# Performance work log

Hardware: AMD Instinct MI355X
Metric: run time of the kernel (lower is better)

## Reference

```python
import math
import jax, jax.numpy as jnp
from jax import lax


D_MODEL = 1024
BATCH = 8
SEQ = 8192
DEPTH = 1
DEC_BATCH = 2
DEC_SEQ = 16384

A_HEADS = 4
A_QK_DIM = 64
A_V_DIM = 2 * A_QK_DIM
A_WIDTH = A_HEADS * A_V_DIM
A_ROPE_DIM = A_QK_DIM // 4
B_HEADS = 4
B_NOPE_DIM = 128
B_ROPE_DIM = 64
B_V_DIM = 128
B_WIDTH = B_HEADS * B_V_DIM
Q_LORA = 384
KV_LORA = 256
MIX_WIDTH = A_WIDTH + B_WIDTH
ROPE_THETA = 500000.0
NORM_EPS = 1e-6
Q_BLOCK = 128

IN_SPLIT = (2 * A_HEADS * A_QK_DIM,
            2 * A_HEADS * A_QK_DIM,
            A_WIDTH,
            A_WIDTH,
            Q_LORA,
            KV_LORA,
            B_ROPE_DIM,
            B_WIDTH)
IN_COLS = 2 * A_HEADS * A_QK_DIM * 2 + 2 * A_WIDTH + Q_LORA + KV_LORA + B_ROPE_DIM + B_WIDTH


def rmsnorm(x, g):
    xf = x.astype(jnp.float32)
    y = xf * lax.rsqrt(jnp.mean(xf * xf, axis=-1, keepdims=True) + NORM_EPS)
    return (y * g.astype(jnp.float32)).astype(x.dtype)


def split_cols(x, sizes):
    idx = []
    acc = 0
    for n in sizes[:-1]:
        acc += n
        idx.append(acc)
    return jnp.split(x, idx, axis=-1)


def rope_tables(seq, dim):
    inv_freq = jnp.float32(ROPE_THETA) ** (-jnp.arange(0, dim, 2, dtype=jnp.float32) / dim)
    ang = jnp.arange(seq, dtype=jnp.float32)[:, None] * inv_freq[None, :]
    return jnp.cos(ang), jnp.sin(ang)


def apply_rope(x, cos, sin):
    half = x.shape[-1] // 2
    x1, x2 = x[..., :half], x[..., half:]
    cos = cos.astype(x.dtype)
    sin = sin.astype(x.dtype)
    return jnp.concatenate([x1 * cos - x2 * sin, x2 * cos + x1 * sin], axis=-1)


def sweep_query_blocks(block_fn, queries):
    b, s = queries[0].shape[:2]
    nb = s // Q_BLOCK
    blocks = tuple(jnp.moveaxis(q.reshape((b, nb, Q_BLOCK) + q.shape[2:]), 1, 0) for q in queries)
    out = lax.map(lambda qb: block_fn(*qb), blocks)
    out = jnp.moveaxis(out, 0, 1)
    return out.reshape((b, s) + out.shape[3:])


def diff_attention(q1, q2, k1, k2, v, lam):
    scale = A_QK_DIM ** -0.5

    def block(q1b, q2b):
        s1 = jnp.einsum('bqhd,bkhd->bhqk', q1b, k1).astype(jnp.float32) * scale
        s2 = jnp.einsum('bqhd,bkhd->bhqk', q2b, k2).astype(jnp.float32) * scale
        w = jax.nn.softmax(s1, axis=-1) - lam * jax.nn.softmax(s2, axis=-1)
        return jnp.einsum('bhqk,bkhe->bqhe', w.astype(v.dtype), v)

    return sweep_query_blocks(block, (q1, q2))


def mla_attention(qn, qr, kn, kr, v):
    scale = (B_NOPE_DIM + B_ROPE_DIM) ** -0.5

    def block(qnb, qrb):
        s = (jnp.einsum('bqhd,bkhd->bhqk', qnb, kn)
             + jnp.einsum('bqhr,bkr->bhqk', qrb, kr)).astype(jnp.float32) * scale
        p = jax.nn.softmax(s, axis=-1)
        return jnp.einsum('bhqk,bkhe->bqhe', p.astype(v.dtype), v)

    return sweep_query_blocks(block, (qn, qr))


def encoder_layer(x, c, layer, w_ada, b_ada, g_pre, w_in, lambda_q1, lambda_k1, lambda_q2, lambda_k2,
                  g_subln, g_cq, w_uq, g_ckv, w_ukv, w_out, g_post):
    b, s, _ = x.shape
    lambda_init = 0.8 - 0.6 * math.exp(-0.3 * layer)

    mod = jax.nn.silu(c) @ w_ada + b_ada
    shift, scale, gate = jnp.split(mod, 3, axis=-1)
    h = rmsnorm(x, g_pre) * (1 + scale[:, None, :]) + shift[:, None, :]

    proj = h @ w_in
    aq, ak, av, ag, cq, ckv, kr, bg = split_cols(proj, IN_SPLIT)

    cos_a, sin_a = rope_tables(s, A_ROPE_DIM)
    cos_a4, sin_a4 = cos_a[:, None, None, :], sin_a[:, None, None, :]
    aq = aq.reshape(b, s, A_HEADS, 2, A_QK_DIM)
    ak = ak.reshape(b, s, A_HEADS, 2, A_QK_DIM)
    aq = jnp.concatenate([apply_rope(aq[..., :A_ROPE_DIM], cos_a4, sin_a4), aq[..., A_ROPE_DIM:]], axis=-1)
    ak = jnp.concatenate([apply_rope(ak[..., :A_ROPE_DIM], cos_a4, sin_a4), ak[..., A_ROPE_DIM:]], axis=-1)
    av = av.reshape(b, s, A_HEADS, A_V_DIM)
    lam = (jnp.exp(jnp.sum(lambda_q1.astype(jnp.float32) * lambda_k1.astype(jnp.float32)))
           - jnp.exp(jnp.sum(lambda_q2.astype(jnp.float32) * lambda_k2.astype(jnp.float32)))
           + lambda_init)
    oa = diff_attention(aq[..., 0, :], aq[..., 1, :], ak[..., 0, :], ak[..., 1, :], av, lam)
    oa = rmsnorm(oa, g_subln) * (1.0 - lambda_init)
    ya = oa.reshape(b, s, A_WIDTH) * jax.nn.silu(ag)

    cos_b, sin_b = rope_tables(s, B_ROPE_DIM)
    q = (rmsnorm(cq, g_cq) @ w_uq).reshape(b, s, B_HEADS, B_NOPE_DIM + B_ROPE_DIM)
    qn, qr = q[..., :B_NOPE_DIM], q[..., B_NOPE_DIM:]
    qr = apply_rope(qr, cos_b[:, None, :], sin_b[:, None, :])
    kv = (rmsnorm(ckv, g_ckv) @ w_ukv).reshape(b, s, B_HEADS, B_NOPE_DIM + B_V_DIM)
    kn, vb = kv[..., :B_NOPE_DIM], kv[..., B_NOPE_DIM:]
    kr = apply_rope(kr, cos_b, sin_b)
    ob = mla_attention(qn, qr, kn, kr, vb)
    yb = ob.reshape(b, s, B_WIDTH) * jax.nn.silu(bg)

    out = jnp.concatenate([ya, yb], axis=-1) @ w_out
    return x + gate[:, None, :] * rmsnorm(out, g_post)


def setup_inputs(seed: int = 0) -> dict:
    key = jax.random.key(seed)
    ks = jax.random.split(key, 24)
    f32 = jnp.float32
    nrm = lambda k, shape, s: jax.random.normal(k, shape, f32) * s
    gain = lambda k, shape: 1.0 + 0.02 * jax.random.normal(k, shape, f32)
    L = DEPTH
    return {
        'x_prompt': nrm(ks[0], (BATCH, SEQ, D_MODEL), 1.0),
        'x_sample': nrm(ks[1], (DEC_BATCH, DEC_SEQ, D_MODEL), 1.0),
        'c_prompt': nrm(ks[2], (BATCH, D_MODEL), 1.0),
        'c_sample': nrm(ks[3], (DEC_BATCH, D_MODEL), 1.0),
        'w_ada': nrm(ks[4], (L, D_MODEL, 3 * D_MODEL), 0.3 * D_MODEL ** -0.5),
        'b_ada': nrm(ks[5], (L, 3 * D_MODEL), 0.01),
        'g_pre': gain(ks[6], (L, D_MODEL)),
        'w_in': nrm(ks[7], (L, D_MODEL, IN_COLS), D_MODEL ** -0.5),
        'lambda_q1': nrm(ks[8], (L, A_QK_DIM), 0.1),
        'lambda_k1': nrm(ks[9], (L, A_QK_DIM), 0.1),
        'lambda_q2': nrm(ks[10], (L, A_QK_DIM), 0.1),
        'lambda_k2': nrm(ks[11], (L, A_QK_DIM), 0.1),
        'g_subln': gain(ks[12], (L, A_V_DIM)),
        'g_cq': gain(ks[13], (L, Q_LORA)),
        'w_uq': nrm(ks[14], (L, Q_LORA, B_HEADS * (B_NOPE_DIM + B_ROPE_DIM)), Q_LORA ** -0.5),
        'g_ckv': gain(ks[15], (L, KV_LORA)),
        'w_ukv': nrm(ks[16], (L, KV_LORA, B_HEADS * (B_NOPE_DIM + B_V_DIM)), KV_LORA ** -0.5),
        'w_out': nrm(ks[17], (L, MIX_WIDTH, D_MODEL), MIX_WIDTH ** -0.5),
        'g_post': gain(ks[18], (L, D_MODEL)),
    }


def reference(x_prompt, x_sample, c_prompt, c_sample, w_ada, b_ada, g_pre, w_in, lambda_q1, lambda_k1,
              lambda_q2, lambda_k2, g_subln, g_cq, w_uq, g_ckv, w_ukv, w_out, g_post):
    y_prompt = x_prompt
    y_sample = x_sample
    for layer in range(DEPTH):
        lp = (w_ada[layer], b_ada[layer], g_pre[layer], w_in[layer], lambda_q1[layer], lambda_k1[layer],
              lambda_q2[layer], lambda_k2[layer], g_subln[layer], g_cq[layer], w_uq[layer], g_ckv[layer],
              w_ukv[layer], w_out[layer], g_post[layer])
        y_prompt = encoder_layer(y_prompt, c_prompt, layer, *lp)
        y_sample = encoder_layer(y_sample, c_sample, layer, *lp)
    return (y_prompt, y_sample)
```

## Files before the change

kernel.hip:

```cpp
#include <hip/hip_runtime.h>
#include <hip/hip_bf16.h>
#include <hip/hip_cooperative_groups.h>
#include <cstdio>
#include <cstdint>
namespace cg = cooperative_groups;

using bf16 = __hip_bfloat16;
using bf16x8 = __attribute__((ext_vector_type(8))) short;
using s16x4  = __attribute__((ext_vector_type(4))) short;
using f32x16 = __attribute__((ext_vector_type(16))) float;
using u32x4  = __attribute__((ext_vector_type(4))) unsigned;

constexpr int SHM_V_ = 16384;
constexpr int DM = 1024, TP = 65536, TS = 32768, T = TP + TS, SP = 8192, SS = 16384;
constexpr int INC = 3264;
constexpr float EPS = 1e-6f;
constexpr float QSCALE_A = 0.125f * 1.4426950408889634f, QSCALE_B = 0.07216878364870322f * 1.4426950408889634f;
constexpr int NTHR = 512;
constexpr size_t MiB = 1ull << 20;
constexpr size_t OFF_H = 0, OFF_Y = 0, OFF_SBG = 192 * MiB, OFF_CQ = 288 * MiB, OFF_CKV = 360 * MiB, OFF_QB = 408 * MiB, OFF_KB = 552 * MiB,
                 OFF_VB = 696 * MiB, OFF_OUTB = 408 * MiB, OFF_WIN = 792 * MiB, OFF_WUQ = 800 * MiB, OFF_WUKV = 801 * MiB, OFF_WOUT = 802 * MiB,
                 OFF_ROPEA = 804 * MiB, OFF_ROPEB = 805 * MiB, OFF_MOD = 809 * MiB, OFF_LAM = 809 * MiB + 512 * 1024, OFF_SSQ = 810 * MiB,
                 OFF_SSKV = 815 * MiB, OFF_SSO = 818 * MiB, OFF_SCR = 830 * MiB;
constexpr size_t OFF_QA = 0, OFF_KA = 96 * MiB, OFF_VA = 192 * MiB, OFF_SAG = 288 * MiB;
// ... 282 lines not shown
  for (int d0 = 0; d0 < ND; ++d0) {
    if (d0 + LOOK < ND) KLD(d0 + LOOK);
    bf16x8 q;
    if (d0 < NQR) q = qr[d0]; else q = *reinterpret_cast<const bf16x8*>(ql + (d0 - NQR) * 8192);
    p0 = __builtin_amdgcn_mfma_f32_32x32x16_bf16(fa[d0], q, p0, 0, 0, 0);
    p1 = __builtin_amdgcn_mfma_f32_32x32x16_bf16(fb[d0], q, p1, 0, 0, 0);
    SBAR(); }
#undef KLD
}
template <int DQK>
__device__ __forceinline__ void kfrag(const char* Ks, int d, int r32, int hi, bf16x8& fa, bf16x8& fb) {
  const int kx = ((r32 >> 1) & 7) << 4, rb = r32 * (DQK * 2);
  const char* kb_ = Ks + rb + (((d & 3) * 32 + hi * 16) ^ kx) + (d >> 2) * 128;
  fa = *reinterpret_cast<const bf16x8*>(kb_); fb = *reinterpret_cast<const bf16x8*>(kb_ + 32 * (DQK * 2));
}
template <int DQK>
__device__ __forceinline__ void qkt_pre(f32x16& p0, f32x16& p1, const char* Ks, const bf16x8* qr, const bf16x8 (&pf)[4], int r32, int hi) {
  constexpr int ND = DQK / 16;
  bf16x8 fa[ND], fb[ND];
  fa[0] = pf[0]; fb[0] = pf[1]; fa[1] = pf[2]; fb[1] = pf[3];
  p0 = f32x16{}; p1 = f32x16{};
#pragma unroll
  for (int d0 = 0; d0 < ND; ++d0) {
    if (d0 + 2 < ND) kfrag<DQK>(Ks, d0 + 2, r32, hi, fa[d0 + 2], fb[d0 + 2]);
    p0 = __builtin_amdgcn_mfma_f32_32x32x16_bf16(fa[d0], qr[d0], p0, 0, 0, 0);
    p1 = __builtin_amdgcn_mfma_f32_32x32x16_bf16(fb[d0], qr[d0], p1, 0, 0, 0);
    SBAR(); }
}
__device__ __forceinline__ int v_st(int k, int c) { const int kk = k;   return ((kk >> 3) * 4 + (c >> 5)) * 512 + ((kk & 7) * 32 + (c & 31)) * 2; }
__device__ __forceinline__ int v_rd_base(int lane) { return ((lane & 3) << 3) | (((lane >> 2) & 3) << 6) | (((lane >> 4) & 1) << 5) | (((lane >> 5) & 1) << 8); }
constexpr int v_rd_off(int d0, int ks, int half) { return d0 * 512 + ks * 4096 + half * 2048; }
template <int OFF> __device__ __forceinline__ s16x4 tr_read(int vb) {
  return __builtin_amdgcn_ds_read_tr16_b64_v4i16((__attribute__((address_space(3))) s16x4*)(uintptr_t)(unsigned)(vb + OFF));
}
template <int D0> __device__ __forceinline__ void pv_one(f32x16& od, int vb, bf16x8 pa0, bf16x8 pa1, bf16x8 pa2, bf16x8 pa3) {
  const s16x4 l0 = tr_read<v_rd_off(D0, 0, 0)>(vb), h0 = tr_read<v_rd_off(D0, 0, 1)>(vb), l1 = tr_read<v_rd_off(D0, 1, 0)>(vb), h1 = tr_read<v_rd_off(D0, 1, 1)>(vb);
  const s16x4 l2 = tr_read<v_rd_off(D0, 2, 0)>(vb), h2 = tr_read<v_rd_off(D0, 2, 1)>(vb), l3 = tr_read<v_rd_off(D0, 3, 0)>(vb), h3 = tr_read<v_rd_off(D0, 3, 1)>(vb);
  asm volatile("s_waitcnt lgkmcnt(0)" ::: "memory"); SBAR();
#define PK(L, H) (bf16x8){L[0], L[1], L[2], L[3], H[0], H[1], H[2], H[3]}
  od = __builtin_amdgcn_mfma_f32_32x32x16_bf16(pa0, PK(l0, h0), od, 0, 0, 0);
  od = __builtin_amdgcn_mfma_f32_32x32x16_bf16(pa1, PK(l1, h1), od, 0, 0, 0);
  od = __builtin_amdgcn_mfma_f32_32x32x16_bf16(pa2, PK(l2, h2), od, 0, 0, 0);
  od = __builtin_amdgcn_mfma_f32_32x32x16_bf16(pa3, PK(l3, h3), od, 0, 0, 0);
#undef PK
}
template <int KS> __device__ __forceinline__ void pv_ks(f32x16* o, int vb, bf16x8 pa) {
  const s16x4 l0 = tr_read<v_rd_off(0, KS, 0)>(vb), h0 = tr_read<v_rd_off(0, KS, 1)>(vb), l1 = tr_read<v_rd_off(1, KS, 0)>(vb), h1 = tr_read<v_rd_off(1, KS, 1)>(vb);
  const s16x4 l2 = tr_read<v_rd_off(2, KS, 0)>(vb), h2 = tr_read<v_rd_off(2, KS, 1)>(vb), l3 = tr_read<v_rd_off(3, KS, 0)>(vb), h3 = tr_read<v_rd_off(3, KS, 1)>(vb);
  asm volatile("s_waitcnt lgkmcnt(0)" ::: "memory"); SBAR();
#define PK(L, H) (bf16x8){L[0], L[1], L[2], L[3], H[0], H[1], H[2], H[3]}
  o[0] = __builtin_amdgcn_mfma_f32_32x32x16_bf16(pa, PK(l0, h0), o[0], 0, 0, 0);
  o[1] = __builtin_amdgcn_mfma_f32_32x32x16_bf16(pa, PK(l1, h1), o[1], 0, 0, 0);
  o[2] = __builtin_amdgcn_mfma_f32_32x32x16_bf16(pa, PK(l2, h2), o[2], 0, 0, 0);
  o[3] = __builtin_amdgcn_mfma_f32_32x32x16_bf16(pa, PK(l3, h3), o[3], 0, 0, 0);
#undef PK
}
template <int KS> __device__ __forceinline__ void trk(int vb, s16x4 (&t)[8]) {
  t[0] = tr_read<v_rd_off(0, KS, 0)>(vb); t[1] = tr_read<v_rd_off(0, KS, 1)>(vb); t[2] = tr_read<v_rd_off(1, KS, 0)>(vb); t[3] = tr_read<v_rd_off(1, KS, 1)>(vb);
  t[4] = tr_read<v_rd_off(2, KS, 0)>(vb); t[5] = tr_read<v_rd_off(2, KS, 1)>(vb); t[6] = tr_read<v_rd_off(3, KS, 0)>(vb); t[7] = tr_read<v_rd_off(3, KS, 1)>(vb);
}
__device__ __forceinline__ void mfk(f32x16* o, const s16x4 (&t)[8], bf16x8 pa) {
#define PK(L, H) (bf16x8){L[0], L[1], L[2], L[3], H[0], H[1], H[2], H[3]}
  o[0] = __builtin_amdgcn_mfma_f32_32x32x16_bf16(pa, PK(t[0], t[1]), o[0], 0, 0, 0);
  o[1] = __builtin_amdgcn_mfma_f32_32x32x16_bf16(pa, PK(t[2], t[3]), o[1], 0, 0, 0);
  o[2] = __builtin_amdgcn_mfma_f32_32x32x16_bf16(pa, PK(t[4], t[5]), o[2], 0, 0, 0);
  o[3] = __builtin_amdgcn_mfma_f32_32x32x16_bf16(pa, PK(t[6], t[7]), o[3], 0, 0, 0);
#undef PK
}
__device__ __forceinline__ void pv_pre(f32x16* o, int vb, s16x4 (&ta)[8], bf16x8 pa0, bf16x8 pa1, bf16x8 pa2, bf16x8 pa3) {
  s16x4 tb[8];
  trk<1>(vb, tb); SBAR(); mfk(o, ta, pa0); SBAR();
  trk<2>(vb, ta); SBAR(); mfk(o, tb, pa1); SBAR();
  trk<3>(vb, tb); SBAR(); mfk(o, ta, pa2); SBAR();
  mfk(o, tb, pa3);
}
__device__ __forceinline__ void pv_d0(f32x16* o, int vb, bf16x8 pa0, bf16x8 pa1, bf16x8 pa2, bf16x8 pa3) {
  s16x4 ta[8]; trk<0>(vb, ta); pv_pre(o, vb, ta, pa0, pa1, pa2, pa3);
}

template <int DQK, int SDEPTH, int NQR>
__device__ __forceinline__ void attn_body(const bf16* __restrict__ Qb, const bf16* __restrict__ Kh, const bf16* __restrict__ Vh, int seq, char* lds, float* __restrict__ Ow) {
  constexpr int SHM_K = AC<DQK>::SHM_K, NKC = AC<DQK>::NKC, ND0 = AC<DQK>::ND0, NL = NKC + 2;
  int tid_ = threadIdx.x; asm volatile("" : "+v"(tid_));
  const int tid = tid_, wid = tid >> 6, lane = tid & 63, r32 = lane & 31, hi = lane >> 5;
  char* V_lds = lds; char* K_lds = lds + 2 * SHM_V;
  float* wsf = (float*)(lds + 2 * SHM_V + 2 * SHM_K) + wid * 64; float* li_l = wsf; float* al_l = wsf + 32;
  float m_reg = -1e30f, l_reg = 0; bf16x8 qr[NQR]; f32x16 o[4];
  char* ql = lds + 2 * SHM_V + 2 * SHM_K + 2048 + tid * 16;
#pragma unroll
  for (int d = 0; d < 4; ++d) o[d] = f32x16{};
  const bf16* Qw = Qb + (long)(wid * 32 + r32) * DQK + hi * 8;
#pragma unroll
  for (int d0 = 0; d0 < NQR; ++d0) qr[d0] = *reinterpret_cast<const bf16x8*>(Qw + d0 * 16);
  int kso[NKC];
#pragma unroll
  for (int i = 0; i < NKC; ++i) { const int c = tid + i * 512, row = c / (DQK / 8), cc = c % (DQK / 8); kso[i] = kswz<DQK>(row, cc * 16); }
  const int vst0 = v_st(tid >> 4, (tid & 15) * 8), vst1 = v_st(32 + (tid >> 4), (tid & 15) * 8);
  const int vb0 = (int)(uintptr_t)V_lds + v_rd_base(lane);
  struct { bf16x8 v0, v1, k[NKC]; } sr_[SDEPTH];
#define SLOAD(i, k0) do { const bf16* vp_ = Vh + (long)(k0) * 128 + tid * 8; sr_[i].v0 = *reinterpret_cast<const bf16x8*>(vp_); sr_[i].v1 = *reinterpret_cast<const bf16x8*>(vp_ + 4096); \
    const bf16* kp_ = Kh + (long)(k0) * DQK + tid * 8; _Pragma("unroll") for (int q_ = 0; q_ < NKC; ++q_) sr_[i].k[q_] = *reinterpret_cast<const bf16x8*>(kp_ + q_ * 4096); } while (0)
#define SWRITE(b, i) do { *reinterpret_cast<bf16x8*>(V_lds + (b) * SHM_V + vst0) = sr_[i].v0; *reinterpret_cast<bf16x8*>(V_lds + (b) * SHM_V + vst1) = sr_[i].v1; \
    _Pragma("unroll") for (int q_ = 0; q_ < NKC; ++q_) *reinterpret_cast<bf16x8*>(K_lds + (b) * SHM_K + kso[q_]) = sr_[i].k[q_]; } while (0)
#define SWAIT() do { if constexpr (SDEPTH == 2) { if constexpr (NL == 3) asm volatile("s_waitcnt vmcnt(3)" ::: "memory"); else asm volatile("s_waitcnt vmcnt(5)" ::: "memory"); } \
    else asm volatile("s_waitcnt vmcnt(0)" ::: "memory"); } while (0)
#define RESC(a) do { if (__any((a) < 1.f)) { if (hi == 0) al_l[r32] = (a); asm volatile("s_waitcnt lgkmcnt(0)" ::: "memory"); \
    _Pragma("unroll") for (int d = 0; d < 4; ++d) _Pragma("unroll") for (int r = 0; r < 16; ++r) o[d][r] *= al_l[crow(r, hi)]; } } while (0)
  f32x16 pA0, pA1, pB0, pB1; float mnA, mnB, alA, alB; bf16x8 pa0, pa1, pa2, pa3; const int NTL = seq / 64;
  constexpr int SE = 0, SO = SDEPTH - 1;
  __syncthreads();
#pragma unroll
  for (int d0 = NQR; d0 < ND0; ++d0) *reinterpret_cast<bf16x8*>(ql + (d0 - NQR) * 8192) = *reinterpret_cast<const bf16x8*>(Qw + d0 * 16);
  SLOAD(SE, 0); asm volatile("s_waitcnt vmcnt(0)" ::: "memory"); SWRITE(0, SE); __syncthreads();
  qkt<DQK, NQR>(pA0, pA1, K_lds, qr, ql, r32, hi); partialSM<DQK>(pA0, pA1, m_reg, mnA, alA);
  SLOAD(SO, 64); if constexpr (SDEPTH == 2) { if (2 < NTL) SLOAD(SE, 128); }
  SWAIT(); SWRITE(1, SO); __syncthreads();
  for (int j = 1; j + 1 < NTL; j += 2) {
    SBAR(); qkt<DQK, NQR>(pB0, pB1, K_lds + SHM_K, qr, ql, r32, hi);
    finishSM(pA0, pA1, alA, l_reg, pa0, pa1, pa2, pa3); SBAR();
    SLOAD(SO, (j + SDEPTH) * 64); SBAR();
    pv_d0(o, vb0, pa0, pa1, pa2, pa3); partialSM<DQK>(pB0, pB1, m_reg, mnB, alB);
    __syncthreads(); SWAIT(); SWRITE(0, SE);
    RESC(alB); __syncthreads();
    SBAR(); qkt<DQK, NQR>(pA0, pA1, K_lds, qr, ql, r32, hi);
    finishSM(pB0, pB1, alB, l_reg, pa0, pa1, pa2, pa3); SBAR();
    if (SDEPTH == 1 || j + 3 < NTL) SLOAD(SE, (j + 1 + SDEPTH) * 64); SBAR();
    pv_d0(o, vb0 + SHM_V, pa0, pa1, pa2, pa3); partialSM<DQK>(pA0, pA1, m_reg, mnA, alA);
    __syncthreads(); SWAIT(); SWRITE(1, SO);
    RESC(alA); __syncthreads();
  }
  SBAR(); qkt<DQK, NQR>(pB0, pB1, K_lds + SHM_K, qr, ql, r32, hi);
  finishSM(pA0, pA1, alA, l_reg, pa0, pa1, pa2, pa3); SBAR();
  pv_d0(o, vb0, pa0, pa1, pa2, pa3); partialSM<DQK>(pB0, pB1, m_reg, mnB, alB);
  __syncthreads(); RESC(alB);
  finishSM(pB0, pB1, alB, l_reg, pa0, pa1, pa2, pa3); SBAR();
  pv_d0(o, vb0 + SHM_V, pa0, pa1, pa2, pa3);
  if (hi == 0) li_l[r32] = l_reg;
  asm volatile("s_waitcnt lgkmcnt(0)" ::: "memory");
  float* Owv = Ow + (wid * 32 + 4 * hi) * 128 + r32;
  asm volatile("" : "+v"(Owv));
#pragma unroll
  for (int r = 0; r < 16; ++r) { const float rl = __builtin_amdgcn_rcpf(li_l[crow(r, hi)]);
#pragma unroll
    for (int d = 0; d < 4; ++d) Owv[crow(r, 0) * 128 + d * 32] = o[d][r] * rl; }
#undef SLOAD
#undef SWRITE
#undef SWAIT
#undef RESC
}

template <int DQK, int NQR>
__device__ __forceinline__ void attn_body_simple(const bf16* __restrict__ Qb, const bf16* __restrict__ Kh, const bf16* __restrict__ Vh, int seq, char* lds, float* __restrict__ Ow) {
  constexpr int SHM_K = AC<DQK>::SHM_K, NKC = AC<DQK>::NKC, ND0 = AC<DQK>::ND0;
  int tid_ = threadIdx.x; asm volatile("" : "+v"(tid_));
  const int tid = tid_, wid = tid >> 6, lane = tid & 63, r32 = lane & 31, hi = lane >> 5;
  char* V_lds = lds; char* K_lds = lds + 2 * SHM_V;
  float* wsf = (float*)(lds + 2 * SHM_V + 2 * SHM_K) + wid * 64; float* li_l = wsf; float* al_l = wsf + 32;
  float m_reg = -1e30f, l_reg = 0; bf16x8 qr[NQR]; f32x16 o[4];
  char* ql = lds + 2 * SHM_V + 2 * SHM_K + 2048 + tid * 16;
#pragma unroll
  for (int d = 0; d < 4; ++d) o[d] = f32x16{};
  const bf16* Qw = Qb + (long)(wid * 32 + r32) * DQK + hi * 8;
#pragma unroll
  for (int d0 = 0; d0 < NQR; ++d0) qr[d0] = *reinterpret_cast<const bf16x8*>(Qw + d0 * 16);
  int kso[NKC];
#pragma unroll
  for (int i = 0; i < NKC; ++i) { const int c = tid + i * 512, row = c / (DQK / 8), cc = c % (DQK / 8); kso[i] = kswz<DQK>(row, cc * 16); }
  const int vst0 = v_st(tid >> 4, (tid & 15) * 8), vst1 = v_st(32 + (tid >> 4), (tid & 15) * 8);
  const int vb0 = (int)(uintptr_t)V_lds + v_rd_base(lane);
  bf16x8 sv0, sv1, sk[NKC];
#define SLOAD(k0) do { const bf16* vp_ = Vh + (long)(k0) * 128 + tid * 8; sv0 = *reinterpret_cast<const bf16x8*>(vp_); sv1 = *reinterpret_cast<const bf16x8*>(vp_ + 4096); \
    const bf16* kp_ = Kh + (long)(k0) * DQK + tid * 8; _Pragma("unroll") for (int q_ = 0; q_ < NKC; ++q_) sk[q_] = *reinterpret_cast<const bf16x8*>(kp_ + q_ * 4096); } while (0)
#define SWRITE(b) do { *reinterpret_cast<bf16x8*>(V_lds + (b) * SHM_V + vst0) = sv0; *reinterpret_cast<bf16x8*>(V_lds + (b) * SHM_V + vst1) = sv1; \
    _Pragma("unroll") for (int q_ = 0; q_ < NKC; ++q_) *reinterpret_cast<bf16x8*>(K_lds + (b) * SHM_K + kso[q_]) = sk[q_]; } while (0)
#define RESC(a) do { if (__any((a) < 1.f)) { if (hi == 0) al_l[r32] = (a); asm volatile("s_waitcnt lgkmcnt(0)" ::: "memory"); \
    _Pragma("unroll") for (int d = 0; d < 4; ++d) _Pragma("unroll") for (int r = 0; r < 16; ++r) o[d][r] *= al_l[crow(r, hi)]; } } while (0)
  f32x16 p0, p1; float mn, al; bf16x8 pa0, pa1, pa2, pa3; const int NTL = seq / 64;
  __syncthreads();
#pragma unroll
  for (int d0 = NQR; d0 < ND0; ++d0) *reinterpret_cast<bf16x8*>(ql + (d0 - NQR) * 8192) = *reinterpret_cast<const bf16x8*>(Qw + d0 * 16);
  SLOAD(0); asm volatile("s_waitcnt vmcnt(0)" ::: "memory"); SWRITE(0); __syncthreads();
#pragma nounroll
  for (int j = 0; j < NTL; ++j) {
    const int b = j & 1;
    if (j + 1 < NTL) SLOAD((j + 1) * 64);
    SBAR(); qkt<DQK, NQR>(p0, p1, K_lds + b * SHM_K, qr, ql, r32, hi);
    partialSM<DQK>(p0, p1, m_reg, mn, al);
    RESC(al);
    finishSM(p0, p1, al, l_reg, pa0, pa1, pa2, pa3); SBAR();
    pv_d0(o, vb0 + b * SHM_V, pa0, pa1, pa2, pa3);
    if (j + 1 < NTL) SWRITE(b ^ 1);
    __syncthreads();
  }
  if (hi == 0) li_l[r32] = l_reg;
  asm volatile("s_waitcnt lgkmcnt(0)" ::: "memory");
  float* Owv = Ow + (wid * 32 + 4 * hi) * 128 + r32;
  asm volatile("" : "+v"(Owv));
#pragma unroll
  for (int r = 0; r < 16; ++r) { const float rl = __builtin_amdgcn_rcpf(li_l[crow(r, hi)]);
#pragma unroll
    for (int d = 0; d < 4; ++d) Owv[crow(r, 0) * 128 + d * 32] = o[d][r] * rl; }
#undef SLOAD
#undef SWRITE
#undef RESC
}

template <int D0> __device__ __forceinline__ void tr8(int vb, s16x4 (&t)[8]) {
  t[0] = tr_read<v_rd_off(D0, 0, 0)>(vb); t[1] = tr_read<v_rd_off(D0, 0, 1)>(vb); t[2] = tr_read<v_rd_off(D0, 1, 0)>(vb); t[3] = tr_read<v_rd_off(D0, 1, 1)>(vb);
  t[4] = tr_read<v_rd_off(D0, 2, 0)>(vb); t[5] = tr_read<v_rd_off(D0, 2, 1)>(vb); t[6] = tr_read<v_rd_off(D0, 3, 0)>(vb); t[7] = tr_read<v_rd_off(D0, 3, 1)>(vb);
}
__device__ __forceinline__ void mf4(f32x16& od, const s16x4 (&t)[8], bf16x8 pa0, bf16x8 pa1, bf16x8 pa2, bf16x8 pa3) {
#define PK(L, H) (bf16x8){L[0], L[1], L[2], L[3], H[0], H[1], H[2], H[3]}
  od = __builtin_amdgcn_mfma_f32_32x32x16_bf16(pa0, PK(t[0], t[1]), od, 0, 0, 0);
  od = __builtin_amdgcn_mfma_f32_32x32x16_bf16(pa1, PK(t[2], t[3]), od, 0, 0, 0);
  od = __builtin_amdgcn_mfma_f32_32x32x16_bf16(pa2, PK(t[4], t[5]), od, 0, 0, 0);
  od = __builtin_amdgcn_mfma_f32_32x32x16_bf16(pa3, PK(t[6], t[7]), od, 0, 0, 0);
#undef PK
}
__device__ __forceinline__ void pv_pipe(f32x16* o, int vb, bf16x8 pa0, bf16x8 pa1, bf16x8 pa2, bf16x8 pa3) {
  s16x4 ta[8], tb[8];
  tr8<0>(vb, ta);
  tr8<1>(vb, tb); asm volatile("s_waitcnt lgkmcnt(8)" ::: "memory"); SBAR(); mf4(o[0], ta, pa0, pa1, pa2, pa3); SBAR();
  tr8<2>(vb, ta); asm volatile("s_waitcnt lgkmcnt(8)" ::: "memory"); SBAR(); mf4(o[1], tb, pa0, pa1, pa2, pa3); SBAR();
  tr8<3>(vb, tb); asm volatile("s_waitcnt lgkmcnt(8)" ::: "memory"); SBAR(); mf4(o[2], ta, pa0, pa1, pa2, pa3); SBAR();
  asm volatile("s_waitcnt lgkmcnt(0)" ::: "memory"); SBAR(); mf4(o[3], tb, pa0, pa1, pa2, pa3);
}
constexpr float BIGSUM = 16384.f, BIG0 = 1.0995116e12f  , TINY0 = 9.094947e-13f  ;
template <int DQK>
__device__ __forceinline__ float softmax_nomax(f32x16& p0, f32x16& p1, float& m_reg, float& l_reg, bool& mzero, bool first, const char* Ks, const bf16x8* qr, int r32, int hi,
                                               bf16x8& pa0, bf16x8& pa1, bf16x8& pa2, bf16x8& pa3) {
  float alpha = 1.f, ps = 0.f; bool ok;
  if (mzero) {
#pragma unroll
    for (int r = 0; r < 16; ++r) { p0[r] = __builtin_amdgcn_exp2f(p0[r]); p1[r] = __builtin_amdgcn_exp2f(p1[r]); }
#pragma unroll
    for (int r = 0; r < 16; ++r) ps += p0[r];
#pragma unroll
    for (int r = 0; r < 16; ++r) ps += p1[r];
    ok = __all(ps <= BIG0 && (!first || ps >= TINY0));
  } else {
#pragma unroll
    for (int r = 0; r < 16; ++r) { p0[r] = __builtin_amdgcn_exp2f(p0[r] - m_reg); p1[r] = __builtin_amdgcn_exp2f(p1[r] - m_reg); }
#pragma unroll
    for (int r = 0; r < 16; ++r) ps += p0[r];
#pragma unroll
    for (int r = 0; r < 16; ++r) ps += p1[r];
    ok = __all(ps <= BIGSUM);
  }
  if (__builtin_expect(!ok, 0)) {
    qkt<DQK, DQK / 16>(p0, p1, Ks, qr, nullptr, r32, hi);
    float pmax = p0[0];
#pragma unroll
    for (int r = 1; r < 16; ++r) pmax = fmaxf(pmax, p0[r]);
#pragma unroll
    for (int r = 0; r < 16; ++r) pmax = fmaxf(pmax, p1[r]);
    { auto rr = __builtin_amdgcn_permlane32_swap(__float_as_uint(pmax), __float_as_uint(pmax), false, false);
      pmax = fmaxf(__uint_as_float(rr[0]), __uint_as_float(rr[1])); }
    const float mn = first ? pmax : fmaxf(m_reg, pmax);
    alpha = first ? 1.f : __builtin_amdgcn_exp2f(m_reg - mn); m_reg = mn; mzero = false;
    ps = 0.f;
#pragma unroll
    for (int r = 0; r < 16; ++r) { p0[r] = __builtin_amdgcn_exp2f(p0[r] - mn); p1[r] = __builtin_amdgcn_exp2f(p1[r] - mn); }
#pragma unroll
    for (int r = 0; r < 16; ++r) ps += p0[r] + p1[r];
  }
  l_reg = l_reg * alpha + ps;
#define PK4(P, BASE, OUT) do { u32x4 w = {cvtpk(P[BASE + 0], P[BASE + 1]), cvtpk(P[BASE + 2], P[BASE + 3]), cvtpk(P[BASE + 4], P[BASE + 5]), cvtpk(P[BASE + 6], P[BASE + 7])}; \
    OUT = *reinterpret_cast<bf16x8*>(&w); } while (0)
  PK4(p0, 0, pa0); PK4(p0, 8, pa1); PK4(p1, 0, pa2); PK4(p1, 8, pa3);
#undef PK4
  return alpha;
}
template <int DQK>
__device__ __forceinline__ void attn_body_stag(const bf16* __restrict__ Qb, const bf16* __restrict__ Kh, const bf16* __restrict__ Vh, int seq, char* lds, float* __restrict__ Ow) {
  constexpr int SHM_K = AC<DQK>::SHM_K, NKC = AC<DQK>::NKC, ND0 = AC<DQK>::ND0;
  int tid_ = threadIdx.x; asm volatile("" : "+v"(tid_));
  const int tid = tid_, wid = tid >> 6, lane = tid & 63, r32 = lane & 31, hi = lane >> 5;
  const int g = __builtin_amdgcn_readfirstlane(wid >> 2);
  char* V_lds = lds; char* K_lds = lds + 3 * SHM_V;
  float* wsf = (float*)(lds + 3 * SHM_V + 3 * SHM_K) + wid * 64; float* li_l = wsf; float* al_l = wsf + 32;
  float m_reg = 0.f, l_reg = 0; bool mzero = true; bf16x8 qr[ND0]; f32x16 o[4];
#pragma unroll
  for (int d = 0; d < 4; ++d) o[d] = f32x16{};
  const bf16* Qw = Qb + (long)(wid * 32 + r32) * DQK + hi * 8;
#pragma unroll
  for (int d0 = 0; d0 < ND0; ++d0) qr[d0] = *reinterpret_cast<const bf16x8*>(Qw + d0 * 16);
  int kso[NKC];
#pragma unroll
  for (int i = 0; i < NKC; ++i) { const int c = tid + i * 512, row = c / (DQK / 8), cc = c % (DQK / 8); kso[i] = kswz<DQK>(row, cc * 16); }
  const int vst0 = v_st(tid >> 4, (tid & 15) * 8), vst1 = v_st(32 + (tid >> 4), (tid & 15) * 8);
  const int vb0 = (int)(uintptr_t)V_lds + v_rd_base(lane);
  bf16x8 sv0, sv1, sk[NKC];
#define SLOADV(t) do { const bf16* vp_ = Vh + (long)(t) * (64 * 128) + tid * 8; sv0 = *reinterpret_cast<const bf16x8*>(vp_); sv1 = *reinterpret_cast<const bf16x8*>(vp_ + 4096); } while (0)
#define SLOADK(t) do { const bf16* kp_ = Kh + (long)(t) * (64 * DQK) + tid * 8; _Pragma("unroll") for (int q_ = 0; q_ < NKC; ++q_) sk[q_] = *reinterpret_cast<const bf16x8*>(kp_ + q_ * 4096); } while (0)
#define VWRITE(b) do { *reinterpret_cast<bf16x8*>(V_lds + (b) * SHM_V + vst0) = sv0; *reinterpret_cast<bf16x8*>(V_lds + (b) * SHM_V + vst1) = sv1; } while (0)
#define KWRITE(b) do { _Pragma("unroll") for (int q_ = 0; q_ < NKC; ++q_) *reinterpret_cast<bf16x8*>(K_lds + (b) * SHM_K + kso[q_]) = sk[q_]; } while (0)
#define RESC(a) do { if (__any((a) < 1.f)) { if (hi == 0) al_l[r32] = (a); asm volatile("s_waitcnt lgkmcnt(0)" ::: "memory"); \
    _Pragma("unroll") for (int d = 0; d < 4; ++d) _Pragma("unroll") for (int r = 0; r < 16; ++r) o[d][r] *= al_l[crow(r, hi)]; } } while (0)
  f32x16 p0, p1; float mn, al; bf16x8 pa0, pa1, pa2, pa3; const int NTL = seq / 64;
  __syncthreads();
  SLOADK(0); SLOADV(0); asm volatile("s_waitcnt vmcnt(0)" ::: "memory"); KWRITE(0); VWRITE(0);
  __syncthreads();
  SLOADV(1); SLOADK(1);
#define STAGE_SEAM(j) do { if ((j) + 1 < NTL) { VWRITE(knext); KWRITE(knext); } __syncthreads(); \
    if ((j) + 2 < NTL) { SLOADV((j) + 2); SLOADK((j) + 2); } } while (0)
  int kcur = 0, knext = 1;
  bf16x8 pf[4];
  if constexpr (DQK == 64) { kfrag<DQK>(K_lds, 0, r32, hi, pf[0], pf[1]); kfrag<DQK>(K_lds, 1, r32, hi, pf[2], pf[3]); }
#pragma nounroll
  for (int j = 0; j < NTL; ++j) {
    SBAR(); __builtin_amdgcn_s_setprio(1);
    if constexpr (DQK == 64) qkt_pre<DQK>(p0, p1, K_lds + kcur * SHM_K, qr, pf, r32, hi);
    else qkt<DQK, ND0>(p0, p1, K_lds + kcur * SHM_K, qr, nullptr, r32, hi);
    __builtin_amdgcn_s_setprio(0); SBAR();
    if (g == 1) STAGE_SEAM(j);
    s16x4 ta[8]; trk<0>(vb0 + kcur * SHM_V, ta);
    SBAR(); al = softmax_nomax<DQK>(p0, p1, m_reg, l_reg, mzero, j == 0, K_lds + kcur * SHM_K, qr, r32, hi, pa0, pa1, pa2, pa3); RESC(al); SBAR();
    if (g == 0) STAGE_SEAM(j);
    if constexpr (DQK == 64) { if (j + 1 < NTL) { kfrag<DQK>(K_lds + knext * SHM_K, 0, r32, hi, pf[0], pf[1]); kfrag<DQK>(K_lds + knext * SHM_K, 1, r32, hi, pf[2], pf[3]); } }
    SBAR(); __builtin_amdgcn_s_setprio(1); pv_pre(o, vb0 + kcur * SHM_V, ta, pa0, pa1, pa2, pa3); __builtin_amdgcn_s_setprio(0);
    kcur = knext; knext = knext == 2 ? 0 : knext + 1;
  }
#undef STAGE_SEAM
  l_reg = xor32_add(l_reg);
  if (hi == 0) li_l[r32] = l_reg;
  asm volatile("s_waitcnt lgkmcnt(0)" ::: "memory");
  float* Owv = Ow + (wid * 32 + 4 * hi) * 128 + r32;
  asm volatile("" : "+v"(Owv));
#pragma unroll
  for (int r = 0; r < 16; ++r) { const float rl = __builtin_amdgcn_rcpf(li_l[crow(r, hi)]);
#pragma unroll
    for (int d = 0; d < 4; ++d) Owv[crow(r, 0) * 128 + d * 32] = o[d][r] * rl; }
#undef SLOADV
#undef SLOADK
#undef VWRITE
#undef KWRITE
#undef RESC
}

__device__ __forceinline__ void attnA_item(const Params& p, int isS, int pair, int qb, char* lds) {
  const int S = isS ? SS : SP;
  const long rbaseA = (isS ? (long)TP * 8 : 0) + (long)pair * 2 * S, rbaseV = (isS ? (long)TP * 4 : 0) + (long)pair * S;
  const bf16* QA = (const bf16*)((const char*)p.out + OFF_QA); const bf16* KA = (const bf16*)((const char*)p.out + OFF_KA);
  const bf16* VA = (const bf16*)((const char*)p.out + OFF_VA);
  const int tid = threadIdx.x, wid = tid >> 6, lane = tid & 63, r32 = lane & 31, hi = lane >> 5;
  float* scr = reinterpret_cast<float*>(p.ws + OFF_SCR) + (long)blockIdx.x * (2 * 256 * 128);
#pragma nounroll
  for (int map = 0; map < 2; ++map)
    attn_body_stag<64>(QA + (rbaseA + (long)map * S + qb * 256) * 64, KA + (rbaseA + (long)map * S) * 64, VA + rbaseV * 128, S, lds, scr + map * (256 * 128));
  const float lam = *reinterpret_cast<const float*>(p.ws + OFF_LAM);
  const int b = pair >> 2, hd = pair & 3;
  const long tokbase = (isS ? (long)TP : 0) + (long)b * S + qb * 256 + wid * 32;
  const bf16* sag = (const bf16*)((const char*)p.out + OFF_SAG);
  bf16* y = (bf16*)(p.ws + OFF_Y);
  const float* sw = scr + (wid * 32) * 128 + r32;
  float gs[4];
#pragma unroll
  for (int d = 0; d < 4; ++d) gs[d] = p.g_subln[d * 32 + r32] * 0.8f;
#pragma nounroll
  for (int r = 0; r < 16; ++r) {
    const int row = crow(r, hi);
    float v[4], ss = 0;
#pragma unroll
    for (int d = 0; d < 4; ++d) { v[d] = sw[row * 128 + d * 32] - lam * sw[256 * 128 + row * 128 + d * 32]; ss += v[d] * v[d]; }
    ss += __shfl_xor(ss, 1); ss += __shfl_xor(ss, 2); ss += __shfl_xor(ss, 4); ss += __shfl_xor(ss, 8); ss += __shfl_xor(ss, 16);
    const float rs = rsqrtf(ss * (1.f / 128.f) + EPS);
    const long tok = tokbase + row;
#pragma unroll
    for (int d = 0; d < 4; ++d) {
      const int col = hd * 128 + d * 32 + r32;
      const float g = bf2f(*reinterpret_cast<const unsigned short*>(sag + tok * 512 + col));
      y[tok * DM + col] = __float2bfloat16(v[d] * rs * gs[d] * g);
    }
  }
}
__device__ __forceinline__ void attnB_item(const Params& p, int isS, int pair, int qb, char* lds) {
  const int S = isS ? SS : SP;
  const long rbaseV = (isS ? (long)TP * 4 : 0) + (long)pair * S;
  const int tid = threadIdx.x, wid = tid >> 6, lane = tid & 63, r32 = lane & 31, hi = lane >> 5;
  float* scr = reinterpret_cast<float*>(p.ws + OFF_SCR) + (long)blockIdx.x * (2 * 256 * 128);
  attn_body_stag<192>((const bf16*)(p.ws + OFF_QB) + (rbaseV + qb * 256) * 192, (const bf16*)(p.ws + OFF_KB) + rbaseV * 192,
                    (const bf16*)(p.ws + OFF_VB) + rbaseV * 128, S, lds, scr);
  const int b = pair >> 2, hd = pair & 3;
  const long tokbase = (isS ? (long)TP : 0) + (long)b * S + qb * 256 + wid * 32;
  const bf16* sbg = (const bf16*)(p.ws + OFF_SBG);
  bf16* y = (bf16*)(p.ws + OFF_Y);
  const float* sw = scr + (wid * 32) * 128 + r32;
#pragma nounroll
  for (int r = 0; r < 16; ++r) {
    const int row = crow(r, hi);
    const long tok = tokbase + row;
#pragma unroll
    for (int d = 0; d < 4; ++d) {
      const int col = hd * 128 + d * 32 + r32;
      const float g = bf2f(*reinterpret_cast<const unsigned short*>(sbg + tok * 512 + col));
      y[tok * DM + 512 + col] = __float2bfloat16(sw[row * 128 + d * 32] * g);
    }
  }
}

__device__ __forceinline__ void cvt_wT(const float* __restrict__ W, bf16* __restrict__ WT, int K, int N, const float* __restrict__ gain, long gtid, long nthr) {
  const long total = (long)(K / 8) * N;
  for (long idx = gtid; idx < total; idx += nthr) {
    const int k8 = (int)(idx / N), n = (int)(idx - (long)k8 * N);
    float v[8];
#pragma unroll
    for (int i = 0; i < 8; ++i) { v[i] = W[(long)(k8 * 8 + i) * N + n]; if (gain) v[i] *= gain[k8 * 8 + i]; }
    u32x4 w = {cvtpk(v[0], v[1]), cvtpk(v[2], v[3]), cvtpk(v[4], v[5]), cvtpk(v[6], v[7])};
    *reinterpret_cast<u32x4*>(WT + (long)n * K + k8 * 8) = w;
  }
}
__device__ __forceinline__ void phase0(const Params& p, char* lds) {
  const int tid = threadIdx.x;
  const long gtid = (long)blockIdx.x * NTHR + tid, nthr = (long)gridDim.x * NTHR;
  cvt_wT(p.w_in, (bf16*)(p.ws + OFF_WIN), 1024, INC, nullptr, gtid, nthr);
  cvt_wT(p.w_uq, (bf16*)(p.ws + OFF_WUQ), 384, 768, p.g_cq, gtid, nthr);
  cvt_wT(p.w_ukv, (bf16*)(p.ws + OFF_WUKV), 256, 1024, p.g_ckv, gtid, nthr);
  cvt_wT(p.w_out, (bf16*)(p.ws + OFF_WOUT), 1024, 1024, nullptr, gtid, nthr);
  for (long idx = gtid; idx < 16384L * 40; idx += nthr) {
    const int pos = (int)(idx / 40), j = (int)(idx - (long)pos * 40);
    const bool isA = j < 8; const int i = isA ? j : j - 8; const float dim = isA ? 16.f : 64.f;
    const float inv = powf(500000.0f, -(float)(2 * i) / dim);
    const float ang = (float)pos * inv;
    double rev = (double)ang * 0.15915494309189535; rev -= floor(rev);
    const double qd = floor(4.0 * rev + 0.5);
    const double th = (rev - 0.25 * qd) * 6.283185307179586, t2 = th * th;
    const double sn = th * (1.0 + t2 * (-1.0 / 6 + t2 * (1.0 / 120 + t2 * (-1.0 / 5040 + t2 * (1.0 / 362880 + t2 * (-1.0 / 39916800 + t2 * (1.0 / 6227020800.0)))))));
    const double cn = 1.0 + t2 * (-0.5 + t2 * (1.0 / 24 + t2 * (-1.0 / 720 + t2 * (1.0 / 40320 + t2 * (-1.0 / 3628800 + t2 * (1.0 / 479001600.0 + t2 * (-1.0 / 87178291200.0)))))));
    const int qi = ((int)qd) & 3;
    float2 cs;
    cs.x = (float)(qi == 0 ? cn : qi == 1 ? -sn : qi == 2 ? -cn : sn);
    cs.y = (float)(qi == 0 ? sn : qi == 1 ? cn : qi == 2 ? -sn : -cn);
    float2* dst = isA ? reinterpret_cast<float2*>(p.ws + OFF_ROPEA) + (long)pos * 8 + i : reinterpret_cast<float2*>(p.ws + OFF_ROPEB) + (long)pos * 32 + i;
    *dst = cs;
  }
  if (gtid == 0) {
    float d1 = 0, d2 = 0;
    for (int i = 0; i < 64; ++i) { d1 += p.lq1[i] * p.lk1[i]; d2 += p.lq2[i] * p.lk2[i]; }
    *reinterpret_cast<float*>(p.ws + OFF_LAM) = expf(d1) - expf(d2) + 0.2f;
  }
  const int mb = (int)gridDim.x - 1 - (int)blockIdx.x;
  if (mb < 48) {
    float* sc = reinterpret_cast<float*>(lds);
    float* red = sc + 10240;
    for (int i = tid; i < 10240; i += NTHR) { const int b = i >> 10, k = i & 1023; const float v = b < 8 ? p.c_prompt[b * 1024 + k] : p.c_sample[(b - 8) * 1024 + k]; sc[i] = silu_f(v); }
    __syncthreads();
    const int col = tid & 63, kg = tid >> 6;
    float a0 = 0, a1 = 0, a2 = 0, a3 = 0, a4 = 0, a5 = 0, a6 = 0, a7 = 0, a8 = 0, a9 = 0;
#pragma unroll 16
    for (int k = kg * 128; k < kg * 128 + 128; ++k) {
      const float w = p.w_ada[(long)k * 3072 + mb * 64 + col];
      a0 += sc[k] * w; a1 += sc[1024 + k] * w; a2 += sc[2048 + k] * w; a3 += sc[3072 + k] * w; a4 += sc[4096 + k] * w;
      a5 += sc[5120 + k] * w; a6 += sc[6144 + k] * w; a7 += sc[7168 + k] * w; a8 += sc[8192 + k] * w; a9 += sc[9216 + k] * w;
    }
    float* rr = red + kg * 640 + col;
    rr[0] = a0; rr[64] = a1; rr[128] = a2; rr[192] = a3; rr[256] = a4; rr[320] = a5; rr[384] = a6; rr[448] = a7; rr[512] = a8; rr[576] = a9;
    __syncthreads();
    for (int i = tid; i < 640; i += NTHR) {
      float s = 0;
#pragma unroll
      for (int g = 0; g < 8; ++g) s += red[g * 640 + i];
      const int b = i >> 6, c = i & 63;
      reinterpret_cast<float*>(p.ws + OFF_MOD)[b * 3072 + mb * 64 + c] = s + p.b_ada[mb * 64 + c];
    }
    __syncthreads();
  }
}
__device__ __forceinline__ void phase0b(const Params& p) {
  const int tid = threadIdx.x, wid = tid >> 6, lane = tid & 63;
  const float* mod = reinterpret_cast<const float*>(p.ws + OFF_MOD);
  bf16* h = (bf16*)(p.ws + OFF_H);
  const int nw = gridDim.x * 8;
  for (int row0 = blockIdx.x * 8 + wid; row0 < T; row0 += nw * 4) {
    float4 v[4][4];
#pragma unroll
    for (int q = 0; q < 4; ++q) {
      const int row = row0 + q * nw;
      if (row < T) {
        const float* xr = row < TP ? p.x_prompt + (long)row * DM : p.x_sample + (long)(row - TP) * DM;
#pragma unroll
        for (int i = 0; i < 4; ++i) v[q][i] = *reinterpret_cast<const float4*>(xr + i * 256 + lane * 4);
      }
    }
#pragma unroll
    for (int q = 0; q < 4; ++q) {
      const int row = row0 + q * nw;
      if (row < T) {
        const int bm = row < TP ? row >> 13 : 8 + ((row - TP) >> 14);
        float ss = 0;
#pragma unroll
        for (int i = 0; i < 4; ++i) ss += v[q][i].x * v[q][i].x + v[q][i].y * v[q][i].y + v[q][i].z * v[q][i].z + v[q][i].w * v[q][i].w;
#pragma unroll
        for (int m = 1; m < 64; m <<= 1) ss += __shfl_xor(ss, m);
        const float rs = rsqrtf(ss * (1.f / 1024.f) + EPS);
#pragma unroll
        for (int i = 0; i < 4; ++i) {
          const int c = i * 256 + lane * 4;
          const float4 g = *reinterpret_cast<const float4*>(p.g_pre + c);
          const float4 sh = *reinterpret_cast<const float4*>(mod + bm * 3072 + c), sc = *reinterpret_cast<const float4*>(mod + bm * 3072 + 1024 + c);
          st4(h + (long)row * DM + c, v[q][i].x * rs * g.x * (1.f + sc.x) + sh.x, v[q][i].y * rs * g.y * (1.f + sc.y) + sh.y,
              v[q][i].z * rs * g.z * (1.f + sc.z) + sh.z, v[q][i].w * rs * g.w * (1.f + sc.w) + sh.w);
        }
      }
    }
  }
}
__device__ __forceinline__ void phase4(const Params& p) {
  const int tid = threadIdx.x, wid = tid >> 6, lane = tid & 63;
  const float* mod = reinterpret_cast<const float*>(p.ws + OFF_MOD);
  const bf16* ob = (const bf16*)(p.ws + OFF_OUTB);
  const float* sso = reinterpret_cast<const float*>(p.ws + OFF_SSO);
  const int nw = gridDim.x * 8;
  for (int row0 = blockIdx.x * 8 + wid; row0 < T; row0 += nw * 4) {
    float4 x[4][4]; uint2 ou[4][4]; float ssv[4];
#pragma unroll
    for (int q = 0; q < 4; ++q) {
      const int row = row0 + q * nw;
      if (row < T) {
        const float* xr = row < TP ? p.x_prompt + (long)row * DM : p.x_sample + (long)(row - TP) * DM;
        ssv[q] = lane < 32 ? sso[(long)row * 32 + lane] : 0.f;
#pragma unroll
        for (int i = 0; i < 4; ++i) { const int c = i * 256 + lane * 4; { using f32x4 = __attribute__((ext_vector_type(4))) float; const f32x4 xv = __builtin_nontemporal_load(reinterpret_cast<const f32x4*>(xr + c)); x[q][i] = make_float4(xv[0], xv[1], xv[2], xv[3]); } ou[q][i] = *reinterpret_cast<const uint2*>(ob + (long)row * DM + c); }
      }
    }
#pragma unroll
    for (int q = 0; q < 4; ++q) {
      const int row = row0 + q * nw;
      if (row < T) {
        const int bm = row < TP ? row >> 13 : 8 + ((row - TP) >> 14);
        float ss = ssv[q];
#pragma unroll
        for (int m = 1; m < 64; m <<= 1) ss += __shfl_xor(ss, m);
        const float rs = rsqrtf(ss * (1.f / 1024.f) + EPS);
#pragma unroll
        for (int i = 0; i < 4; ++i) {
          const int c = i * 256 + lane * 4;
          const float4 g = *reinterpret_cast<const float4*>(p.g_post + c), gt = *reinterpret_cast<const float4*>(mod + bm * 3072 + 2048 + c);
          float4 r;
          r.x = x[q][i].x + gt.x * (__uint_as_float(ou[q][i].x << 16) * rs * g.x);
          r.y = x[q][i].y + gt.y * (__uint_as_float(ou[q][i].x & 0xffff0000u) * rs * g.y);
          r.z = x[q][i].z + gt.z * (__uint_as_float(ou[q][i].y << 16) * rs * g.z);
          r.w = x[q][i].w + gt.w * (__uint_as_float(ou[q][i].y & 0xffff0000u) * rs * g.w);
          { using f32x4 = __attribute__((ext_vector_type(4))) float; f32x4 rv = {r.x, r.y, r.z, r.w};
            __builtin_nontemporal_store(rv, reinterpret_cast<f32x4*>(p.out + (long)row * DM + c)); }
        }
      }
    }
  }
}

__global__ void __launch_bounds__(NTHR) hymba_fwd(Params p) {
  extern __shared__ __attribute__((aligned(16))) char lds[];
  cg::grid_group grid = cg::this_grid();
  const int G = gridDim.x, bid = blockIdx.x;

#ifndef PM
#define PM 0xff
#endif
  if (PM & 1) phase0(p, lds);
  grid.sync();
  if (PM & 1) phase0b(p);
  grid.sync();
  for (int v = bid; v < 6528 + 255; v += G) {
    const int i = v & 255, k = v >> 8, st = k * 8 + (i & 7), id = st * 32 + (i >> 3);
    if ((PM & 2) && id < 6528) phase1_tile(p, id / 17, id % 17, lds);
  }
  grid.sync();
  if (PM & 4) for (int id = bid; id < 384 * 7; id += G) phase1b_tile(p, id / 7, id % 7, lds);
  grid.sync();
  for (int it = bid; it < 3072; it += G) {
    int cls, j;
    if (it < 512) { cls = 0; j = it; } else if (it < 1024) { cls = 1; j = it - 512; } else if (it < 2048) { cls = 2; j = it - 1024; } else { cls = 3; j = it - 2048; }
    const int i = j & 255, kk = j >> 8, xcd = i & 7, loc = i >> 3;
    const int isS = cls < 2;
    const int pair = isS ? xcd : kk * 8 + xcd, qb = isS ? kk * 32 + loc : loc;
    if (cls == 0 || cls == 2) { if (PM & 8) attnA_item(p, isS, pair, qb, lds); } else { if (PM & 16) attnB_item(p, isS, pair, qb, lds); }
  }
  grid.sync();
  if (PM & 32) for (int id = bid; id < 384 * 4; id += G) phase3_tile(p, id >> 2, id & 3, lds);
  grid.sync();
  if (PM & 64) phase4(p);
}

extern "C" void kernel_launch(void* const* d_in, const int* in_sizes, int n_in, void* d_out, int out_size, void* d_ws, size_t ws_size, hipStream_t stream) {
  static int grid_blocks = 0;
  if (!grid_blocks) {
    int dev = 0, cus = 0, per_cu = 0;
    hipGetDevice(&dev);
    hipDeviceGetAttribute(&cus, hipDeviceAttributeMultiprocessorCount, dev);
    hipFuncSetAttribute((const void*)hymba_fwd, hipFuncAttributeMaxDynamicSharedMemorySize, LDS_BYTES);
    hipOccupancyMaxActiveBlocksPerMultiprocessor(&per_cu, (const void*)hymba_fwd, NTHR, LDS_BYTES);
    if (per_cu < 1) per_cu = 1;
    if (per_cu > 1) per_cu = 1;
    grid_blocks = cus * per_cu;
    if (grid_blocks > 256) grid_blocks = 256;
  }
  Params p{};
  p.x_prompt = (const float*)d_in[0]; p.x_sample = (const float*)d_in[1]; p.c_prompt = (const float*)d_in[2]; p.c_sample = (const float*)d_in[3];
  p.w_ada = (const float*)d_in[4]; p.b_ada = (const float*)d_in[5]; p.g_pre = (const float*)d_in[6]; p.w_in = (const float*)d_in[7];
  p.lq1 = (const float*)d_in[8]; p.lk1 = (const float*)d_in[9]; p.lq2 = (const float*)d_in[10]; p.lk2 = (const float*)d_in[11];
  p.g_subln = (const float*)d_in[12]; p.g_cq = (const float*)d_in[13]; p.w_uq = (const float*)d_in[14]; p.g_ckv = (const float*)d_in[15];
  p.w_ukv = (const float*)d_in[16]; p.w_out = (const float*)d_in[17]; p.g_post = (const float*)d_in[18];
  p.out = (float*)d_out; p.ws = (char*)d_ws;
  void* args[] = {&p};
  hipError_t e = hipLaunchCooperativeKernel((const void*)hymba_fwd, dim3(grid_blocks), dim3(NTHR), args, LDS_BYTES, stream);
  if (e != hipSuccess) fprintf(stderr, "cooperative launch failed: %s (grid %d)\n", hipGetErrorString(e), grid_blocks);
}
```

Baseline: 8.373 ms.

## Unroll attention tile loop by three with constant buffer indices; revert nontemporal IO

The attention main loop is unrolled three ways so the triple-buffer LDS slot indices become compile-time constants, which removes the runtime kcur/knext rotation and the address arithmetic that goes with it. In the elementwise phases, an opaque asm barrier is placed on threadIdx to steer code generation. Phase4 goes back from nontemporal loads and stores to plain float4 accesses. The unroll triples the loop body, which adds code size and may raise register pressure.

```diff
diff --git a/kernel.hip b/kernel.hip
--- a/kernel.hip
+++ b/kernel.hip
@@ -608,25 +608,28 @@
   SLOADK(0); SLOADV(0); asm volatile("s_waitcnt vmcnt(0)" ::: "memory"); KWRITE(0); VWRITE(0);
   __syncthreads();
   SLOADV(1); SLOADK(1);
-#define STAGE_SEAM(j) do { if ((j) + 1 < NTL) { VWRITE(knext); KWRITE(knext); } __syncthreads(); \
+#define STAGE_SEAM(j, knext) do { if ((j) + 1 < NTL) { VWRITE(knext); KWRITE(knext); } __syncthreads(); \
     if ((j) + 2 < NTL) { SLOADV((j) + 2); SLOADK((j) + 2); } } while (0)
-  int kcur = 0, knext = 1;
   bf16x8 pf[4];
   if constexpr (DQK == 64) { kfrag<DQK>(K_lds, 0, r32, hi, pf[0], pf[1]); kfrag<DQK>(K_lds, 1, r32, hi, pf[2], pf[3]); }
+#define TILE_BODY(j, kcur, knext) do { \
+    SBAR(); __builtin_amdgcn_s_setprio(1); \
+    if constexpr (DQK == 64) qkt_pre<DQK>(p0, p1, K_lds + (kcur) * SHM_K, qr, pf, r32, hi); \
+    else qkt<DQK, ND0>(p0, p1, K_lds + (kcur) * SHM_K, qr, nullptr, r32, hi); \
+    __builtin_amdgcn_s_setprio(0); SBAR(); \
+    if (g == 1) STAGE_SEAM(j, knext); \
+    s16x4 ta[8]; trk<0>(vb0 + (kcur) * SHM_V, ta); \
+    SBAR(); al = softmax_nomax<DQK>(p0, p1, m_reg, l_reg, mzero, (j) == 0, K_lds + (kcur) * SHM_K, qr, r32, hi, pa0, pa1, pa2, pa3); RESC(al); SBAR(); \
+    if (g == 0) STAGE_SEAM(j, knext); \
+    if constexpr (DQK == 64) { if ((j) + 1 < NTL) { kfrag<DQK>(K_lds + (knext) * SHM_K, 0, r32, hi, pf[0], pf[1]); kfrag<DQK>(K_lds + (knext) * SHM_K, 1, r32, hi, pf[2], pf[3]); } } \
+    SBAR(); __builtin_amdgcn_s_setprio(1); pv_pre(o, vb0 + (kcur) * SHM_V, ta, pa0, pa1, pa2, pa3); __builtin_amdgcn_s_setprio(0); } while (0)
 #pragma nounroll
-  for (int j = 0; j < NTL; ++j) {
-    SBAR(); __builtin_amdgcn_s_setprio(1);
-    if constexpr (DQK == 64) qkt_pre<DQK>(p0, p1, K_lds + kcur * SHM_K, qr, pf, r32, hi);
-    else qkt<DQK, ND0>(p0, p1, K_lds + kcur * SHM_K, qr, nullptr, r32, hi);
-    __builtin_amdgcn_s_setprio(0); SBAR();
-    if (g == 1) STAGE_SEAM(j);
-    s16x4 ta[8]; trk<0>(vb0 + kcur * SHM_V, ta);
-    SBAR(); al = softmax_nomax<DQK>(p0, p1, m_reg, l_reg, mzero, j == 0, K_lds + kcur * SHM_K, qr, r32, hi, pa0, pa1, pa2, pa3); RESC(al); SBAR();
-    if (g == 0) STAGE_SEAM(j);
-    if constexpr (DQK == 64) { if (j + 1 < NTL) { kfrag<DQK>(K_lds + knext * SHM_K, 0, r32, hi, pf[0], pf[1]); kfrag<DQK>(K_lds + knext * SHM_K, 1, r32, hi, pf[2], pf[3]); } }
-    SBAR(); __builtin_amdgcn_s_setprio(1); pv_pre(o, vb0 + kcur * SHM_V, ta, pa0, pa1, pa2, pa3); __builtin_amdgcn_s_setprio(0);
-    kcur = knext; knext = knext == 2 ? 0 : knext + 1;
-  }
+  for (int j = 0; j < NTL; j += 3) {
+    TILE_BODY(j, 0, 1);
+    if (j + 1 < NTL) TILE_BODY(j + 1, 1, 2);
+    if (j + 2 < NTL) TILE_BODY(j + 2, 2, 0);
+  }
+#undef TILE_BODY
 #undef STAGE_SEAM
   l_reg = xor32_add(l_reg);
   if (hi == 0) li_l[r32] = l_reg;
@@ -773,7 +776,8 @@
   }
 }
 __device__ __forceinline__ void phase0b(const Params& p) {
-  const int tid = threadIdx.x, wid = tid >> 6, lane = tid & 63;
+  int tid_ = threadIdx.x; asm volatile("" : "+v"(tid_));
+  const int tid = tid_, wid = tid >> 6, lane = tid & 63;
   const float* mod = reinterpret_cast<const float*>(p.ws + OFF_MOD);
   bf16* h = (bf16*)(p.ws + OFF_H);
   const int nw = gridDim.x * 8;
@@ -812,7 +816,8 @@
   }
 }
 __device__ __forceinline__ void phase4(const Params& p) {
-  const int tid = threadIdx.x, wid = tid >> 6, lane = tid & 63;
+  int tid_ = threadIdx.x; asm volatile("" : "+v"(tid_));
+  const int tid = tid_, wid = tid >> 6, lane = tid & 63;
   const float* mod = reinterpret_cast<const float*>(p.ws + OFF_MOD);
   const bf16* ob = (const bf16*)(p.ws + OFF_OUTB);
   const float* sso = reinterpret_cast<const float*>(p.ws + OFF_SSO);
@@ -826,7 +831,7 @@
         const float* xr = row < TP ? p.x_prompt + (long)row * DM : p.x_sample + (long)(row - TP) * DM;
         ssv[q] = lane < 32 ? sso[(long)row * 32 + lane] : 0.f;
 #pragma unroll
-        for (int i = 0; i < 4; ++i) { const int c = i * 256 + lane * 4; { using f32x4 = __attribute__((ext_vector_type(4))) float; const f32x4 xv = __builtin_nontemporal_load(reinterpret_cast<const f32x4*>(xr + c)); x[q][i] = make_float4(xv[0], xv[1], xv[2], xv[3]); } ou[q][i] = *reinterpret_cast<const uint2*>(ob + (long)row * DM + c); }
+        for (int i = 0; i < 4; ++i) { const int c = i * 256 + lane * 4; x[q][i] = *reinterpret_cast<const float4*>(xr + c); ou[q][i] = *reinterpret_cast<const uint2*>(ob + (long)row * DM + c); }
       }
     }
 #pragma unroll
@@ -847,8 +852,7 @@
           r.y = x[q][i].y + gt.y * (__uint_as_float(ou[q][i].x & 0xffff0000u) * rs * g.y);
           r.z = x[q][i].z + gt.z * (__uint_as_float(ou[q][i].y << 16) * rs * g.z);
           r.w = x[q][i].w + gt.w * (__uint_as_float(ou[q][i].y & 0xffff0000u) * rs * g.w);
-          { using f32x4 = __attribute__((ext_vector_type(4))) float; f32x4 rv = {r.x, r.y, r.z, r.w};
-            __builtin_nontemporal_store(rv, reinterpret_cast<f32x4*>(p.out + (long)row * DM + c)); }
+          *reinterpret_cast<float4*>(p.out + (long)row * DM + c) = r;
         }
       }
     }
```

Result: no change. 8.320 ms (-0.6%).
